# Kernel tuning notes

Measured on AMD Instinct MI355X. Metric: run time of the kernel, lower is better.

Reference implementation:

```python
"""Hybrid autoregressive decoder layer with parallel head groups (Hymba-style integration).

Each layer is two adaLN-modulated, post-normalised (DeepNorm) residual sub-layers:
  1) token mixing: one combined input projection whose columns are partitioned among
     head group A = DeepSeek sparse attention (lightning indexer, causal top-k key selection,
        gathered multi-query attention with T5 relative-position bias), and
     head group B = multi-head latent attention (low-rank q and kv, decoupled rotary key);
     group outputs are concatenated over heads and mapped by one output projection;
  2) channel mixing: gated MLP with a causal depthwise width-3 convolution on the gate
     branch between the up-projection and the SiLU.
  x <- LayerNorm(alpha * x + (1 + gate(c)) * sublayer(x * (1 + scale(c)) + shift(c)))
Inputs: x (B,S,D) f32, c (B,D) f32, positions (B,S) int32, per-layer weights stacked on a
leading DEPTH axis, rel_bias (32, A_HEADS) shared by all layers.
Output: (B,S,D).
"""
import math
import jax
import jax.numpy as jnp
from jax import lax
import numpy as np

D_MODEL = 4096
BATCH = 4
SEQ = 2048
DEPTH = 1

A_HEAD_DIM = 128
A_HEADS = D_MODEL // (2 * A_HEAD_DIM)
IDX_HEADS = 32
IDX_HEAD_DIM = 128
IDX_ROPE_DIM = 64
TOPK_MAX = 256
V_HEAD_DIM = 128
B_HEADS = D_MODEL // (2 * V_HEAD_DIM)
Q_LORA_RANK = 1024
KV_LORA_RANK = 512
QK_NOPE_DIM = 128
QK_ROPE_DIM = 64
D_FF = 11008
CONV_WIDTH = 3
REL_BUCKETS = 32
REL_MAX_DIST = 128
ROPE_THETA = 10000.0
Q_BLOCK = 128
LN_EPS = 1e-5
RMS_EPS = 1e-6
NEG_INF = -1e30
DEEPNORM_ALPHA = (2 * DEPTH) ** 0.25
DEEPNORM_BETA = (8 * DEPTH) ** -0.25
MIX_WIDTH = A_HEADS * A_HEAD_DIM + B_HEADS * V_HEAD_DIM
IN_SPLITS = (A_HEADS * A_HEAD_DIM, A_HEAD_DIM, A_HEAD_DIM,
             IDX_HEADS * IDX_HEAD_DIM, IDX_HEAD_DIM, IDX_HEADS,
             Q_LORA_RANK, KV_LORA_RANK, QK_ROPE_DIM)
IN_WIDTH = sum(IN_SPLITS)
SPLIT_POINTS = [int(v) for v in np.cumsum(IN_SPLITS)[:-1]]


def layer_norm(x, g, b):
    xf = x.astype(jnp.float32)
    mu = jnp.mean(xf, axis=-1, keepdims=True)
    var = jnp.mean(jnp.square(xf - mu), axis=-1, keepdims=True)
    y = (xf - mu) * lax.rsqrt(var + LN_EPS)
    return (y * g.astype(jnp.float32) + b.astype(jnp.float32)).astype(x.dtype)


def rms_norm(x, g):
    xf = x.astype(jnp.float32)
    y = xf * lax.rsqrt(jnp.mean(jnp.square(xf), axis=-1, keepdims=True) + RMS_EPS)
    return (y * g.astype(jnp.float32)).astype(x.dtype)


def rope(x, pos):
    half = x.shape[-1] // 2
    freqs = ROPE_THETA ** (-jnp.arange(half, dtype=jnp.float32) / half)
    ang = pos.astype(jnp.float32)[:, :, None] * freqs
    cos = jnp.cos(ang)[:, :, None, :].astype(x.dtype)
    sin = jnp.sin(ang)[:, :, None, :].astype(x.dtype)
    x1, x2 = x[..., :half], x[..., half:]
    return jnp.concatenate([x1 * cos - x2 * sin, x1 * sin + x2 * cos], axis=-1)


def rel_bucket(rel):
    n = jnp.maximum(rel, 0)
    max_exact = REL_BUCKETS // 2
    nf = jnp.maximum(n, 1).astype(jnp.float32)
    large = max_exact + (jnp.log(nf / max_exact) / math.log(REL_MAX_DIST / max_exact)
                         * (REL_BUCKETS - max_exact)).astype(jnp.int32)
    large = jnp.minimum(large, REL_BUCKETS - 1)
    return jnp.where(n < max_exact, n, large)


def dsa_attention(q, k, v, iq, ik, iw, pos, rel_bias):
    B_, S = q.shape[0], q.shape[1]
    topk = min(TOPK_MAX, S // 4)
    nope = IDX_HEAD_DIM - IDX_ROPE_DIM
    iq = jnp.concatenate([iq[..., :nope], rope(iq[..., nope:], pos)], axis=-1)
    ik_h = ik[:, :, None, :]
    ik = jnp.concatenate([ik_h[..., :nope], rope(ik_h[..., nope:], pos)], axis=-1)[:, :, 0, :]
    iw = iw * (IDX_HEADS ** -0.5)
    idx_scale = IDX_HEAD_DIM ** -0.5
    att_scale = A_HEAD_DIM ** -0.5
    key_idx = jnp.arange(S)
    gather = jax.vmap(lambda arr, ii: arr[ii])

    def block(i):
        t0 = i * Q_BLOCK
        qb = lax.dynamic_slice_in_dim(q, t0, Q_BLOCK, axis=1)
        iqb = lax.dynamic_slice_in_dim(iq, t0, Q_BLOCK, axis=1)
        iwb = lax.dynamic_slice_in_dim(iw, t0, Q_BLOCK, axis=1)
        posb = lax.dynamic_slice_in_dim(pos, t0, Q_BLOCK, axis=1)
        tq = t0 + jnp.arange(Q_BLOCK)
        causal = key_idx[None, :] <= tq[:, None]
        dots = jnp.einsum('bthd,bsd->bths', iqb, ik, preferred_element_type=jnp.float32) * idx_scale
        score = jnp.einsum('bths,bth->bts', jax.nn.relu(dots), iwb.astype(jnp.float32))
        score = jnp.where(causal[None], score, NEG_INF)
        _, sel = lax.top_k(score, topk)
        valid = sel <= tq[None, :, None]
        k_sel = gather(k, sel)
        v_sel = gather(v, sel)
        pos_sel = gather(pos, sel)
        bias = rel_bias[rel_bucket(posb[:, :, None] - pos_sel)]
        logits = jnp.einsum('bthd,btkd->bhtk', qb, k_sel, preferred_element_type=jnp.float32) * att_scale
        logits = logits + jnp.transpose(bias, (0, 3, 1, 2)).astype(jnp.float32)
        logits = jnp.where(valid[:, None], logits, NEG_INF)
        p = jax.nn.softmax(logits, axis=-1).astype(v.dtype)
        return jnp.einsum('bhtk,btkd->bthd', p, v_sel)

    out = lax.map(block, jnp.arange(S // Q_BLOCK))
    return jnp.moveaxis(out, 0, 1).reshape(B_, S, A_HEADS * A_HEAD_DIM)


def mla_attention(q_lat, kv_lat, k_rope, pos, q_norm_g, w_uq, kv_norm_g, w_ukv):
    B_, S = q_lat.shape[0], q_lat.shape[1]
    q = (rms_norm(q_lat, q_norm_g) @ w_uq).reshape(B_, S, B_HEADS, QK_NOPE_DIM + QK_ROPE_DIM)
    q = jnp.concatenate([q[..., :QK_NOPE_DIM], rope(q[..., QK_NOPE_DIM:], pos)], axis=-1)
    kv = (rms_norm(kv_lat, kv_norm_g) @ w_ukv).reshape(B_, S, B_HEADS, QK_NOPE_DIM + V_HEAD_DIM)
    k_r = jnp.broadcast_to(rope(k_rope[:, :, None, :], pos), (B_, S, B_HEADS, QK_ROPE_DIM))
    k = jnp.concatenate([kv[..., :QK_NOPE_DIM], k_r], axis=-1)
    v = kv[..., QK_NOPE_DIM:]
    scale = (QK_NOPE_DIM + QK_ROPE_DIM) ** -0.5
    key_idx = jnp.arange(S)

    def block(i):
        t0 = i * Q_BLOCK
        qb = lax.dynamic_slice_in_dim(q, t0, Q_BLOCK, axis=1)
        tq = t0 + jnp.arange(Q_BLOCK)
        logits = jnp.einsum('bthd,bshd->bhts', qb, k, preferred_element_type=jnp.float32) * scale
        logits = jnp.where((key_idx[None, :] <= tq[:, None])[None, None], logits, NEG_INF)
        p = jax.nn.softmax(logits, axis=-1).astype(v.dtype)
        return jnp.einsum('bhts,bshd->bthd', p, v)

    out = lax.map(block, jnp.arange(S // Q_BLOCK))
    return jnp.moveaxis(out, 0, 1).reshape(B_, S, B_HEADS * V_HEAD_DIM)


def causal_dwconv(h, w, b):
    S = h.shape[1]
    hp = jnp.pad(h, ((0, 0), (CONV_WIDTH - 1, 0), (0, 0)))
    out = b
    for j in range(CONV_WIDTH):
        out = out + w[j] * hp[:, j:j + S]
    return out


def conv_glu_ffn(u, w_gate, w_up, conv_w, conv_b, w_down):
    g = causal_dwconv(u @ w_gate, conv_w, conv_b)
    return (jax.nn.silu(g) * (u @ w_up)) @ w_down


def setup_inputs(seed: int = 0) -> dict:
    key = jax.random.key(seed)
    ks = jax.random.split(key, 24)
    f32 = jnp.float32
    L = DEPTH

    def nrm(k, shape, scale):
        return jax.random.normal(k, shape, f32) * scale

    x = nrm(ks[0], (BATCH, SEQ, D_MODEL), 1.0)
    c = nrm(ks[1], (BATCH, D_MODEL), 1.0)
    positions = (jax.random.randint(ks[2], (BATCH, 1), 0, 1024, dtype=jnp.int32)
                 + jnp.arange(SEQ, dtype=jnp.int32)[None, :])
    w_ada = nrm(ks[3], (L, D_MODEL, 6 * D_MODEL), 0.1 * D_MODEL ** -0.5)
    b_ada = nrm(ks[4], (L, 6 * D_MODEL), 0.01)
    col_scale = np.ones((IN_WIDTH,), np.float32)
    v_off = IN_SPLITS[0] + IN_SPLITS[1]
    col_scale[v_off:v_off + A_HEAD_DIM] = DEEPNORM_BETA
    w_in = nrm(ks[5], (L, D_MODEL, IN_WIDTH), D_MODEL ** -0.5) * jnp.asarray(col_scale)
    rel_bias = nrm(ks[6], (REL_BUCKETS, A_HEADS), 0.5)
    q_norm_g = 1.0 + nrm(ks[7], (L, Q_LORA_RANK), 0.02)
    w_uq = nrm(ks[8], (L, Q_LORA_RANK, B_HEADS * (QK_NOPE_DIM + QK_ROPE_DIM)), Q_LORA_RANK ** -0.5)
    kv_norm_g = 1.0 + nrm(ks[9], (L, KV_LORA_RANK), 0.02)
    w_uk = nrm(ks[10], (L, KV_LORA_RANK, B_HEADS, QK_NOPE_DIM), KV_LORA_RANK ** -0.5)
    w_uv = nrm(ks[11], (L, KV_LORA_RANK, B_HEADS, V_HEAD_DIM), DEEPNORM_BETA * KV_LORA_RANK ** -0.5)
    w_ukv = jnp.concatenate([w_uk, w_uv], axis=-1).reshape(L, KV_LORA_RANK, B_HEADS * (QK_NOPE_DIM + V_HEAD_DIM))
    w_o = nrm(ks[12], (L, MIX_WIDTH, D_MODEL), DEEPNORM_BETA * MIX_WIDTH ** -0.5)
    ln1_g = 1.0 + nrm(ks[13], (L, D_MODEL), 0.02)
    ln1_b = nrm(ks[14], (L, D_MODEL), 0.02)
    w_gate = nrm(ks[15], (L, D_MODEL, D_FF), D_MODEL ** -0.5)
    w_up = nrm(ks[16], (L, D_MODEL, D_FF), DEEPNORM_BETA * D_MODEL ** -0.5)
    conv_w = nrm(ks[17], (L, CONV_WIDTH, D_FF), CONV_WIDTH ** -0.5)
    conv_b = nrm(ks[18], (L, D_FF), 0.02)
    w_down = nrm(ks[19], (L, D_FF, D_MODEL), DEEPNORM_BETA * D_FF ** -0.5)
    ln2_g = 1.0 + nrm(ks[20], (L, D_MODEL), 0.02)
    ln2_b = nrm(ks[21], (L, D_MODEL), 0.02)
    return {'x': x, 'c': c, 'positions': positions, 'w_ada': w_ada, 'b_ada': b_ada,
            'w_in': w_in, 'rel_bias': rel_bias, 'q_norm_g': q_norm_g, 'w_uq': w_uq,
            'kv_norm_g': kv_norm_g, 'w_ukv': w_ukv, 'w_o': w_o, 'ln1_g': ln1_g, 'ln1_b': ln1_b,
            'w_gate': w_gate, 'w_up': w_up, 'conv_w': conv_w, 'conv_b': conv_b,
            'w_down': w_down, 'ln2_g': ln2_g, 'ln2_b': ln2_b}


def reference(x, c, positions, w_ada, b_ada, w_in, rel_bias, q_norm_g, w_uq, kv_norm_g, w_ukv,
              w_o, ln1_g, ln1_b, w_gate, w_up, conv_w, conv_b, w_down, ln2_g, ln2_b):
    B_, S = x.shape[0], x.shape[1]
    c_act = jax.nn.silu(c)
    for l in range(DEPTH):
        mod = (c_act @ w_ada[l] + b_ada[l])[:, None, :]
        sh_a, sc_a, g_a, sh_f, sc_f, g_f = jnp.split(mod, 6, axis=-1)
        u = x * (1 + sc_a) + sh_a
        a_q, a_k, a_v, i_q, i_k, i_w, b_ql, b_kvl, b_kr = jnp.split(u @ w_in[l], SPLIT_POINTS, axis=-1)
        y_a = dsa_attention(a_q.reshape(B_, S, A_HEADS, A_HEAD_DIM), a_k, a_v,
                            i_q.reshape(B_, S, IDX_HEADS, IDX_HEAD_DIM), i_k, i_w,
                            positions, rel_bias)
        y_b = mla_attention(b_ql, b_kvl, b_kr, positions, q_norm_g[l], w_uq[l], kv_norm_g[l], w_ukv[l])
        mix = jnp.concatenate([y_a, y_b], axis=-1) @ w_o[l]
        x = layer_norm(DEEPNORM_ALPHA * x + (1 + g_a) * mix, ln1_g[l], ln1_b[l])
        u = x * (1 + sc_f) + sh_f
        y = conv_glu_ffn(u, w_gate[l], w_up[l], conv_w[l], conv_b[l], w_down[l])
        x = layer_norm(DEEPNORM_ALPHA * x + (1 + g_f) * y, ln2_g[l], ln2_b[l])
    return x
```

## Files before the change

kernel.hip:

```cpp
#include <hip/hip_runtime.h>
#include <cstdio>
#include <cstdint>

namespace pg8 {
#define PG8_LAS __attribute__((address_space(3)))
typedef unsigned short bf16_t;
typedef short bf16x8 __attribute__((ext_vector_type(8)));
typedef float f32x4 __attribute__((ext_vector_type(4)));
typedef unsigned u32x4 __attribute__((ext_vector_type(4)));
constexpr int BM = 256, BK = 64, HALF = 128, HTB = HALF * BK * 2  , STAGE_BYTES = 8 * HTB, NXCD = 8, WGM = 8;

__host__ __device__ __forceinline__ int lds_byte(int r, int c) { const int st = (r >> 4) * 2 + (c >> 5), rr = r & 15, cc = c & 31, ob = rr * 64 + cc * 2; return st * 1024 + (ob ^ (((ob >> 9) & 1) << 5)); }
__host__ __device__ __forceinline__ void stage_rc(int b, int& R, int& C) { const int st = b / 1024, sb = b % 1024, swz = sb ^ (((sb >> 9) & 1) << 5); R = (st >> 1) * 16 + swz / 64; C = (st & 1) * 32 + (swz % 64) / 2; }
__host__ __device__ __forceinline__ int perm32(int rho) { const int n = rho >> 4, i = rho & 15; return 8 * (i >> 2) + 4 * n + (i & 3); }

struct Unit { int pm, pn; };
struct Gemm { const bf16_t* A; const bf16_t* Bt; int lda, K; };
typedef int i32x4 __attribute__((ext_vector_type(4)));
typedef int i32x8 __attribute__((ext_vector_type(8)));
__device__ __forceinline__ i32x8 cat8(bf16x8 lo, bf16x8 hi) { return __builtin_shufflevector(__builtin_bit_cast(i32x4, lo), __builtin_bit_cast(i32x4, hi), 0, 1, 2, 3, 4, 5, 6, 7); }

struct StaticOrder {
    int nM, nN, nwg, G, c;
    __host__ __device__ void init(int M, int N, int G_, int c_) { nM = M / BM; nN = N / BM; nwg = nM * nN; G = G_; c = c_; }
// ... 2 lines not shown
        int wgid = (int)L; { const int q = nwg / NXCD, r = nwg % NXCD, xcd = wgid % NXCD, off = wgid / NXCD; wgid = (xcd < r ? xcd * (q + 1) : r * (q + 1) + (xcd - r) * q) + off; }
        const int nig = WGM * nN, gid = wgid / nig, fm = gid * WGM, gsz = (nM - fm) < WGM ? (nM - fm) : WGM;
        u.pm = fm + ((wgid % nig) % gsz); u.pn = (wgid % nig) / gsz; return true;
    }
    __device__ __forceinline__ void a_ready(const Unit&) const {}
    __device__ __forceinline__ void done(const Unit&) const {}
};

__device__ __forceinline__ unsigned cvt_pk_bf16(float lo, float hi) { unsigned r; asm volatile("v_cvt_pk_bf16_f32 %0, %1, %2" : "=v"(r) : "v"(lo), "v"(hi)); return r; }
__device__ __forceinline__ u32x4 pack8(const f32x4 v0, const f32x4 v1) { u32x4 w; w.x = cvt_pk_bf16(v0[0], v0[1]); w.y = cvt_pk_bf16(v0[2], v0[3]); w.z = cvt_pk_bf16(v1[0], v1[1]); w.w = cvt_pk_bf16(v1[2], v1[3]); return w; }
__device__ __forceinline__ void rope8(f32x4& v0, f32x4& v1, const float* rp) {
    const f32x4 c0 = *(const f32x4*)rp, c1 = *(const f32x4*)(rp + 4);
    float a, b;
    a = v0[0] * c0[0] - v0[1] * c0[1]; b = v0[0] * c0[1] + v0[1] * c0[0]; v0[0] = a; v0[1] = b;
    a = v0[2] * c0[2] - v0[3] * c0[3]; b = v0[2] * c0[3] + v0[3] * c0[2]; v0[2] = a; v0[3] = b;
    a = v1[0] * c1[0] - v1[1] * c1[1]; b = v1[0] * c1[1] + v1[1] * c1[0]; v1[0] = a; v1[1] = b;
    a = v1[2] * c1[2] - v1[3] * c1[3]; b = v1[2] * c1[3] + v1[3] * c1[2]; v1[2] = a; v1[3] = b;
}

struct EpiPlain {
    static constexpr bool PERM = true, AFTER_DRAIN = false;
    bf16_t* O; int ldc;
    __device__ __forceinline__ void operator()(const f32x4 (&acc)[2][2][4][2], const Unit& u, int wr, int wc, int fr, int fq) const {
        const int row0 = u.pm * BM + wr * 64 + fr, col0 = u.pn * BM + wc * 32 + 8 * fq;
#pragma unroll
        for (int ai = 0; ai < 2; ++ai)
#pragma unroll
            for (int m = 0; m < 4; ++m) { bf16_t* rowp = O + (size_t)(row0 + ai * HALF + m * 16) * ldc + col0;
#pragma unroll
                for (int bj = 0; bj < 2; ++bj) *(u32x4*)(rowp + bj * HALF) = pack8(acc[ai][bj][m][0], acc[ai][bj][m][1]); }
    }
};

struct EpiProj {
    static constexpr bool PERM = true, AFTER_DRAIN = false;
    bf16_t *AQ, *AKV, *IQ, *IKX, *QL, *KVL; float *IW, *RSQQ, *RSQK; const float* ROPE;
    __device__ __forceinline__ void operator()(const f32x4 (&acc)[2][2][4][2], const Unit& u, int wr, int wc, int fr, int fq) const {
        const int pn = u.pn; bf16_t* dst; int pitch, coff, kind = 0; unsigned ropemask = 0u;
        if (pn < 8) { dst = AQ; pitch = 2048; coff = pn * 256; }
        else if (pn == 8) { dst = AKV; pitch = 256; coff = 0; }
        else if (pn < 25) { dst = IQ; pitch = 4096; coff = (pn - 9) * 256; ropemask = 0xAu; }
        else if (pn == 25) { dst = IKX; pitch = 256; coff = 0; ropemask = 0x6u; kind = 3; }
        else if (pn < 30) { dst = QL; pitch = 1024; coff = (pn - 26) * 256; kind = 1; }
        else { dst = KVL; pitch = 512; coff = (pn - 30) * 256; kind = 2; }
        const int row0 = u.pm * BM + wr * 64 + fr, lc0 = wc * 32 + 8 * fq, i0 = 16 * (wc & 1) + 4 * fq;
#pragma unroll
        for (int ai = 0; ai < 2; ++ai)
#pragma unroll
            for (int m = 0; m < 4; ++m) {
                const int row = row0 + ai * HALF + m * 16; float ss = 0.f;
#pragma unroll
                for (int bj = 0; bj < 2; ++bj) {
                    f32x4 v0 = acc[ai][bj][m][0], v1 = acc[ai][bj][m][1];
                    if (pn < 8) { v0 = v0 * (0.08838834764831845f * 1.4426950408889634f); v1 = v1 * (0.08838834764831845f * 1.4426950408889634f); }
                    if ((ropemask >> (2 * bj + (wc >> 1))) & 1u) rope8(v0, v1, ROPE + ((size_t)row * 32 + i0) * 2);
                    if (kind == 1 || kind == 2) ss += (v0[0] * v0[0] + v0[1] * v0[1]) + (v0[2] * v0[2] + v0[3] * v0[3]) + (v1[0] * v1[0] + v1[1] * v1[1]) + (v1[2] * v1[2] + v1[3] * v1[3]);
                    if (kind == 3 && bj == 1 && wc == 2) { float* iw = IW + (size_t)row * 32 + 8 * fq; *(f32x4*)iw = v0; *(f32x4*)(iw + 4) = v1; }
                    if (kind == 1 || kind == 2) {
                        int w0 = 0, w1 = 0; w0 = __builtin_amdgcn_cvt_pk_fp8_f32(v0[0], v0[1], w0, false); w0 = __builtin_amdgcn_cvt_pk_fp8_f32(v0[2], v0[3], w0, true);
                        w1 = __builtin_amdgcn_cvt_pk_fp8_f32(v1[0], v1[1], w1, false); w1 = __builtin_amdgcn_cvt_pk_fp8_f32(v1[2], v1[3], w1, true);
                        typedef unsigned u32x2 __attribute__((ext_vector_type(2)));
                        *(u32x2*)((unsigned char*)dst + (size_t)row * pitch + coff + lc0 + bj * HALF) = (u32x2){(unsigned)w0, (unsigned)w1}; }
                    else *(u32x4*)(dst + (size_t)row * pitch + coff + lc0 + bj * HALF) = pack8(v0, v1);
                }
                if (kind == 1 || kind == 2) {
                    ss += __shfl_xor(ss, 16); ss += __shfl_xor(ss, 32);
                    if (fq == 0) { if (kind == 1) RSQQ[(size_t)row * 16 + (pn - 26) * 4 + wc] = ss; else RSQK[(size_t)row * 8 + (pn - 30) * 4 + wc] = ss; }
                }
            }
    }
};

template <bool ISQ> struct EpiUp {
    static constexpr bool PERM = true, AFTER_DRAIN = false;
    bf16_t* O; int ldc; const float* RSQ; const float* ROPE;
    __device__ __forceinline__ void operator()(const f32x4 (&acc)[2][2][4][2], const Unit& u, int wr, int wc, int fr, int fq) const {
        const int row0 = u.pm * BM + wr * 64 + fr, col0 = u.pn * BM + wc * 32 + 8 * fq, i0 = 16 * (wc & 1) + 4 * fq;
#pragma unroll
        for (int ai = 0; ai < 2; ++ai)
#pragma unroll
            for (int m = 0; m < 4; ++m) {
                const int row = row0 + ai * HALF + m * 16; float rs;
                if (ISQ) { const f32x4* p = (const f32x4*)(RSQ + (size_t)row * 16); const f32x4 a = p[0], b = p[1], c = p[2], d = p[3];
                    const float s = ((a[0] + a[1]) + (a[2] + a[3])) + ((b[0] + b[1]) + (b[2] + b[3])) + ((c[0] + c[1]) + (c[2] + c[3])) + ((d[0] + d[1]) + (d[2] + d[3]));
                    rs = (0.07216878364870322f * 1.4426950408889634f / 32.0f) / sqrtf(s * (1.0f / 1024.0f) + 1e-6f); }
                else { const f32x4* p = (const f32x4*)(RSQ + (size_t)row * 8); const f32x4 a = p[0], b = p[1];
// ... 163 lines not shown
        cur = nxt; cA = nA; cB = nB; ++ui;
        if constexpr (ALIGN_EPI) { if (wr == 1) PG8_BAR; }
    }
    PG8_WAIT_V(0);
    if constexpr (!ALIGN_EPI) { if (wr == 0) PG8_BAR; }
    PG8_BAR;
    if constexpr (Epi::AFTER_DRAIN) { E.fused(acc, cur, wr, wc, fr, fq, lds, wid, lane); S.done(cur); }
#undef PG8_SA
#undef PG8_SB
#undef PG8_STAGE
#undef PG8_LDA
#undef PG8_LDB
#undef PG8_MMA
#undef PG8_WAIT_V
#undef PG8_WAIT_L
#undef PG8_BAR
#undef PG8_SCHED
}
}
constexpr int NWAVES = 8;
constexpr int BATCH = 4, SEQ = 2048, D = 4096, M = BATCH * SEQ, FF = 11008, NIN = 8192  , NGU = 2 * FF;
constexpr int N_PHASES = 11;
#ifndef DSA_NAIVE
#define DSA_NAIVE 0
#endif
#ifndef MK_ONE_LAUNCH
#define MK_ONE_LAUNCH 1
#endif
constexpr float LN_EPS = 1e-5f, ALPHA = 1.189207115002721f;

constexpr size_t MiB = 1u << 20;
constexpr size_t WS_CTL = 0, CTL_ZERO_BYTES = 1 * MiB;
constexpr size_t WS_MOD = 1 * MiB, WS_ROPE = 2 * MiB, WS_RSQQ = 4 * MiB, WS_RSQK = 4 * MiB + 512 * 1024, WS_IW = 5 * MiB, WS_VTA = 6 * MiB, WS_RS1 = 4 * MiB + 768 * 1024  ;
constexpr size_t WS_WIN = 8 * MiB, WS_WUQ = 72 * MiB, WS_WUKV = 78 * MiB, WS_WO = 82 * MiB, WS_WGU = 114 * MiB, WS_WD = 286 * MiB;
constexpr size_t WS_U = 372 * MiB, WS_AQ = 436 * MiB, WS_AKV = 468 * MiB, WS_IQ = 472 * MiB, WS_IKX = 536 * MiB, WS_QL = 540 * MiB, WS_KVL = 556 * MiB;
constexpr size_t WS_QB = 564 * MiB, WS_KV = 612 * MiB, WS_KN = 612 * MiB, WS_VT = 644 * MiB, WS_SC = 676 * MiB, WS_MIX = 740 * MiB, WS_Z1 = 804 * MiB, WS_X1 = 932 * MiB;
constexpr size_t WS_GU = 436 * MiB  , WS_H = 1060 * MiB, WS_END = 1232 * MiB;
static_assert(WS_GU + (size_t)M * NGU * 2 <= WS_X1, "GU overlay");
constexpr int CW_TMO = 0, CW_CODE = 1, CW_BAR = 4096;

constexpr int RING_OFF = 0, RING_BYTES = 131072;
constexpr int LDSCTL_OFF = 135168, MISC_OFF = LDSCTL_OFF + 320;
constexpr int LDS_BYTES = 147456;

#define GAS __attribute__((address_space(1)))
#define LAS __attribute__((address_space(3)))
typedef unsigned short bf16;
typedef unsigned v4u __attribute__((ext_vector_type(4)));
typedef unsigned v2u __attribute__((ext_vector_type(2)));
typedef float f32x4 __attribute__((ext_vector_type(4)));
typedef float f32x2 __attribute__((ext_vector_type(2)));
typedef GAS unsigned gu32;
#define RLX_AGENT __ATOMIC_RELAXED, __HIP_MEMORY_SCOPE_AGENT
#define LDS_WAIT() asm volatile("s_waitcnt lgkmcnt(0)" ::: "memory")
#define VM_WAIT() asm volatile("s_waitcnt vmcnt(0)" ::: "memory")
__device__ __forceinline__ unsigned f2bf(float f) { unsigned u = __builtin_bit_cast(unsigned, f); return (u + 0x7fffu + ((u >> 16) & 1u)) >> 16; }
__device__ __forceinline__ unsigned pk2(float lo, float hi) { return f2bf(lo) | (f2bf(hi) << 16); }
__device__ __forceinline__ float bflo(unsigned w) { return __builtin_bit_cast(float, w << 16); }
__device__ __forceinline__ float bfhi(unsigned w) { return __builtin_bit_cast(float, w & 0xffff0000u); }

#define XB_TMO      128
#define XB_XCNT(j)  (256  + 64 * (j))
#define XB_XSUB(j)  (1280 + 64 * (j))
#define XB_XGEN(j)  (2304 + 64 * (j))
#define XB_TOP      3328
#define XB_TOPGEN   3392
#define XCD_BAR_WORDS 3456
#define XB_SPIN_CAP (1u << 18)
__device__ __forceinline__ unsigned xb_ld(unsigned* p)              { return __hip_atomic_load(p, __ATOMIC_RELAXED, __HIP_MEMORY_SCOPE_AGENT); }
__device__ __forceinline__ unsigned xb_add(unsigned* p, unsigned v) { return __hip_atomic_fetch_add(p, v, __ATOMIC_RELAXED, __HIP_MEMORY_SCOPE_AGENT); }
// ... 61 lines not shown
__device__ __forceinline__ float wave_sum(float v) {
#pragma unroll
    for (int o = 1; o < 64; o <<= 1) v += __shfl_xor(v, o);
    return v;
}
__device__ __forceinline__ float wave_max(float v) {
#pragma unroll
    for (int o = 1; o < 64; o <<= 1) v = fmaxf(v, __shfl_xor(v, o));
    return v;
}
__device__ __forceinline__ int wave_isum(int v) {
#pragma unroll
    for (int o = 1; o < 64; o <<= 1) v += __shfl_xor(v, o);
    return v;
}
enum { I_X = 0, I_C, I_POS, I_WADA, I_BADA, I_WIN, I_RELB, I_QG, I_WUQ, I_KVG, I_WUKV, I_WO, I_LN1G, I_LN1B, I_WG, I_WU, I_CW, I_CB, I_WD, I_LN2G, I_LN2B };

__device__ const unsigned char BUCKET_TAB[128] = {0, 1, 2, 3, 4, 5, 6, 7, 8, 9, 10, 11, 12, 13, 14, 15, 16, 16, 16, 17, 17, 18, 18, 18, 19, 19, 19, 20, 20, 20, 20, 21, 21, 21, 21, 22, 22, 22, 22, 22, 23, 23, 23, 23, 23, 23, 24, 24, 24, 24, 24, 24, 25, 25, 25, 25, 25, 25, 25, 26, 26, 26, 26, 26, 26, 26, 26, 27, 27, 27, 27, 27, 27, 27, 27, 27, 27, 28, 28, 28, 28, 28, 28, 28, 28, 28, 28, 29, 29, 29, 29, 29, 29, 29, 29, 29, 29, 29, 29, 30, 30, 30, 30, 30, 30, 30, 30, 30, 30, 30, 30, 30, 30, 31, 31, 31, 31, 31, 31, 31, 31, 31, 31, 31, 31, 31, 31, 31};
__device__ const double ROPE_FREV[32] = {
    0.15915494309189535, 0.11934937021124886, 0.08949940160889101, 0.06711508300522726,
    0.050329212104487035, 0.03774158471741977, 0.0283021958306234, 0.02122365276477766,
    0.015915494309189534, 0.011934937021124886, 0.008949940160889102, 0.006711508300522725,
    0.005032921210448704, 0.003774158471741977, 0.00283021958306234, 0.0021223652764777662,
    0.0015915494309189536, 0.0011934937021124885, 0.0008949940160889102, 0.0006711508300522726,
    0.0005032921210448703, 0.00037741584717419774, 0.00028302195830623395, 0.0002122365276477766,
    0.00015915494309189535, 0.00011934937021124886, 8.949940160889102e-05, 6.711508300522725e-05,
    5.0329212104487035e-05, 3.774158471741978e-05, 2.8302195830623396e-05, 2.122365276477766e-05
};

__device__ __forceinline__ int colmap(int kind, int c) {
    if (kind == 0) return c;
    if (kind == 1) {
        if (c < 2304) return c;
        if (c < 6528) { const int base = (c < 6400) ? 2304 : 6400; const int r = c - base, h = r >> 7, d = r & 127;
            if (d < 64) return c; const int j = d - 64; return base + h * 128 + 64 + 2 * (j & 31) + (j >> 5); }
        if (c < 6560) return 6592 + (c - 6528);
        if (c < 7584) return 6656 + (c - 6560);
        if (c < 8096) return 7680 + (c - 7584);
        const int j = c - 8096; return 6528 + 2 * (j & 31) + (j >> 5);
    }
    if (kind == 2) { const int h = c / 192, d = c - h * 192; if (d < 128) return c; const int j = d - 128; return h * 192 + 128 + 2 * (j & 31) + (j >> 5); }
    if (kind == 3) return (c >> 7) * 256 + (c & 127);
    if (kind == 5) return (c >> 8) * 128 + (c & 127) + ((c & 128) ? 2048 : 0);
    return (c >> 7) * 256 + 128 + (c & 127);
}
constexpr int TT_IN = 32 * 64, TT_UQ = 8 * 24, TT_UKV = 4 * 32, TT_O = 32 * 32, TT_G = 32 * 86, TT_D = 86 * 32;
constexpr int TT_TOTAL = TT_IN + TT_UQ + TT_UKV + TT_O + 2 * TT_G + TT_D;
struct TJob { const float* W; const float* scale; bf16* WT; int K, N, kind, k0, n0; float f8s; };
__device__ __forceinline__ TJob tjob(const Frame& F, int t) {
    TJob j; j.scale = nullptr; j.f8s = 0.f; int nnt;
    if (t < TT_IN) { j.W = F.in[I_WIN]; j.WT = (bf16*)(F.ws + WS_WIN); j.K = 4096; j.N = 8160; j.kind = 1; nnt = 64; }
    else if ((t -= TT_IN) < TT_UQ) { j.W = F.in[I_WUQ]; j.scale = F.in[I_QG]; j.WT = (bf16*)(F.ws + WS_WUQ); j.K = 1024; j.N = 3072; j.kind = 2; j.f8s = 32.0f; nnt = 24; }
    else if ((t -= TT_UQ) < TT_UKV) { j.W = F.in[I_WUKV]; j.scale = F.in[I_KVG]; j.WT = (bf16*)(F.ws + WS_WUKV); j.K = 512; j.N = 4096; j.kind = 5; j.f8s = 16.0f; nnt = 32; }
    else if ((t -= TT_UKV) < TT_O) { j.W = F.in[I_WO]; j.WT = (bf16*)(F.ws + WS_WO); j.K = 4096; j.N = 4096; j.kind = 0; j.f8s = 128.0f; nnt = 32; }
    else if ((t -= TT_O) < TT_G) { j.W = F.in[I_WG]; j.WT = (bf16*)(F.ws + WS_WGU); j.K = 4096; j.N = FF; j.kind = 3; nnt = 86; }
    else if ((t -= TT_G) < TT_G) { j.W = F.in[I_WU]; j.WT = (bf16*)(F.ws + WS_WGU); j.K = 4096; j.N = FF; j.kind = 4; nnt = 86; }
    else { t -= TT_G; j.W = F.in[I_WD]; j.WT = (bf16*)(F.ws + WS_WD); j.K = FF; j.N = 4096; j.kind = 0; nnt = 32; }
    j.k0 = (t / nnt) * 128; j.n0 = (t % nnt) * 128; return j;
}
__device__ __forceinline__ void tr_load(const Frame& F, int t, f32x4 (&ld)[8]) {
    const TJob j = tjob(F, t); const int rsub = F.lane >> 5, c4 = F.lane & 31, n = j.n0 + 4 * c4;
#pragma unroll
    for (int i = 0; i < 8; ++i) { const int k = j.k0 + 16 * F.wave + 2 * i + rsub;
        f32x4 v = (f32x4){0.f, 0.f, 0.f, 0.f};
        if (n < j.N) v = __builtin_nontemporal_load((const f32x4*)(j.W + (size_t)k * j.N + n));
        if (j.scale) v = v * j.scale[k];
        ld[i] = v; }
}
__device__ __forceinline__ void p0_prologue(Frame& F) {
    const int g = blockIdx.x, G = F.G;
    { float* ROPE = (float*)(F.ws + WS_ROPE); const int* pos = (const int*)F.in[I_POS];
      for (int idx = g * 512 + F.tid; idx < M * 32; idx += G * 512) { const int m = idx >> 5, i = idx & 31;
          const double r = (double)pos[m] * ROPE_FREV[i]; const float fr = (float)(r - __builtin_floor(r)) * 2.0f;
          ROPE[2 * idx] = cospif(fr); ROPE[2 * idx + 1] = sinpif(fr); } }
    { v4u* z = (v4u*)((bf16*)(F.ws + WS_WIN) + (size_t)6624 * 4096);
      for (int idx = g * 512 + F.tid; idx < 32 * 4096 / 8; idx += G * 512) z[idx] = (v4u){0u, 0u, 0u, 0u}; }
    {
        LAS float* CACT = (LAS float*)F.lds; LAS float* RED = (LAS float*)(F.lds + 65536);
        for (int idx = F.tid; idx < 4 * 4096; idx += 512) { const float c = F.in[I_C][idx]; CACT[idx] = c / (1.0f + __expf(-c)); }
        __syncthreads();
        for (int it = g; it < 256; it += G) {
            const int ln = F.lane < 48 ? F.lane : 47; const float* wp = F.in[I_WADA] + (size_t)(512 * F.wave) * 24576 + it * 96 + 2 * ln;
            f32x2 acc[4];
#pragma unroll
            for (int b = 0; b < 4; ++b) acc[b] = (f32x2){0.f, 0.f};
            for (int k = 0; k < 512; k += 16) {
                f32x2 wv[16];
#pragma unroll
                for (int i = 0; i < 16; ++i) wv[i] = __builtin_nontemporal_load((const f32x2*)(wp + (size_t)(k + i) * 24576));
#pragma unroll
                for (int i = 0; i < 16; ++i)
#pragma unroll
                    for (int b = 0; b < 4; ++b) acc[b] += wv[i] * CACT[b * 4096 + 512 * F.wave + k + i];
            }
            if (F.lane < 48) {
#pragma unroll
                for (int b = 0; b < 4; ++b) *(LAS f32x2*)(RED + (F.wave * 4 + b) * 96 + 2 * F.lane) = acc[b]; }
            __syncthreads();
            if (F.tid < 384) { const int b = F.tid / 96, c = F.tid % 96; float s = F.in[I_BADA][it * 96 + c];
#pragma unroll
              for (int w = 0; w < 8; ++w) s += RED[(w * 4 + b) * 96 + c];
              ((float*)(F.ws + WS_MOD))[b * 24576 + it * 96 + c] = s; }
            __syncthreads();
        }
    }
    {
        const int tb = (int)((long)TT_TOTAL * g / G), te = (int)((long)TT_TOTAL * (g + 1) / G);
        LAS float* T = (LAS float*)F.lds;
        f32x4 ldA[8], ldB[8];
        if (tb < te) tr_load(F, tb, ldA);
        if (tb + 1 < te) tr_load(F, tb + 1, ldB);
#define TR_STEP(LD, t_) do { \
            { const int rsub = F.lane >> 5, c4 = F.lane & 31; \
              _Pragma("unroll") for (int i = 0; i < 8; ++i) { const int k = 16 * F.wave + 2 * i + rsub; *(LAS f32x4*)(T + 132 * k + ((4 * c4) ^ (4 * ((k >> 3) & 15)))) = LD[i]; } } \
            __syncthreads(); \
            const TJob j = tjob(F, (t_)); \
            if ((t_) + 2 < te) tr_load(F, (t_) + 2, LD); \
            { const int c = F.lane & 15; \
              _Pragma("unroll") for (int q = 0; q < 4; ++q) { const int n = (F.lane >> 4) + 4 * F.wave + 32 * q; const LAS float* s = T + 132 * (8 * c) + (n ^ (4 * c)); \
                  if (j.f8s != 0.f) { const float fs = j.f8s; int w0 = 0, w1 = 0; \
                      w0 = __builtin_amdgcn_cvt_pk_fp8_f32(s[0] * fs, s[132] * fs, w0, false); w0 = __builtin_amdgcn_cvt_pk_fp8_f32(s[2 * 132] * fs, s[3 * 132] * fs, w0, true); \
                      w1 = __builtin_amdgcn_cvt_pk_fp8_f32(s[4 * 132] * fs, s[5 * 132] * fs, w1, false); w1 = __builtin_amdgcn_cvt_pk_fp8_f32(s[6 * 132] * fs, s[7 * 132] * fs, w1, true); \
                      if (j.n0 + n < j.N) *(v2u*)((unsigned char*)j.WT + (size_t)colmap(j.kind, j.n0 + n) * j.K + j.k0 + 8 * c) = (v2u){(unsigned)w0, (unsigned)w1}; } \
                  else { v4u o; o.x = pk2(s[0], s[132]); o.y = pk2(s[2 * 132], s[3 * 132]); o.z = pk2(s[4 * 132], s[5 * 132]); o.w = pk2(s[6 * 132], s[7 * 132]); \
                  if (j.n0 + n < j.N) *(v4u*)(j.WT + (size_t)colmap(j.kind, j.n0 + n) * j.K + j.k0 + 8 * c) = o; } } } \
            __syncthreads(); } while (0)
        for (int t = tb; t < te; t += 2) { TR_STEP(ldA, t); if (t + 1 < te) TR_STEP(ldB, t + 1); }
#undef TR_STEP
    }
}

__device__ __forceinline__ void ln_stats(const f32x4 (&v)[16], float& mean, float& rstd) {
    float s = 0.f;
#pragma unroll
    for (int j = 0; j < 16; ++j) s += (v[j][0] + v[j][1]) + (v[j][2] + v[j][3]);
    mean = wave_sum(s) * (1.0f / D); float q = 0.f;
#pragma unroll
    for (int j = 0; j < 16; ++j) { const f32x4 d = v[j] - mean; q += (d[0] * d[0] + d[1] * d[1]) + (d[2] * d[2] + d[3] * d[3]); }
    rstd = 1.0f / sqrtf(wave_sum(q) * (1.0f / D) + LN_EPS);
}
template <int KIND> __device__ __forceinline__ void row_pass(Frame& F) {
    const float* mod = (const float*)(F.ws + WS_MOD); bf16* U = (bf16*)(F.ws + WS_U);
    LAS float* VA = (LAS float*)F.lds; LAS float* VB = VA + 4096;
    const float* src = KIND == 1 ? F.in[I_X] : (KIND == 6 ? (const float*)(F.ws + WS_Z1) : F.out);
    int cur = -1;
    for (int blk = F.vcu; blk < M / 32; blk += F.G) {
        const int bt = blk >> 6;
        if (KIND == 10 ? cur < 0 : bt != cur) {
            __syncthreads();
            const float* mb = mod + (size_t)bt * 24576; const int c = 8 * F.tid;
#pragma unroll
            for (int e = 0; e < 8; e += 4) { f32x4 va, vb;
                if (KIND == 1) { va = *(const f32x4*)(mb + 4096 + c + e) + 1.0f; vb = *(const f32x4*)(mb + c + e); }
                else if (KIND == 6) { const f32x4 s1 = *(const f32x4*)(mb + 4 * 4096 + c + e) + 1.0f; va = *(const f32x4*)(F.in[I_LN1G] + c + e) * s1; vb = *(const f32x4*)(F.in[I_LN1B] + c + e) * s1 + *(const f32x4*)(mb + 3 * 4096 + c + e); }
                else { va = *(const f32x4*)(F.in[I_LN2G] + c + e); vb = *(const f32x4*)(F.in[I_LN2B] + c + e); }
                *(LAS f32x4*)(VA + c + e) = va; *(LAS f32x4*)(VB + c + e) = vb; }
            __syncthreads(); cur = bt;
        }
#pragma unroll 1
        for (int r = 0; r < 4; ++r) { const int m = blk * 32 + 4 * F.wave + r; const char* rp = (const char*)(src + (size_t)m * D); const unsigned lo = (unsigned)F.lane * 16u;
            f32x4 v[16];
#pragma unroll
            for (int j = 0; j < 16; ++j) v[j] = KIND == 1 ? __builtin_nontemporal_load((const f32x4*)(rp + (lo + 1024u * j))) : *(const f32x4*)(rp + (lo + 1024u * j));
            float mean = 0.f, rstd = 1.f;
            if (KIND != 1) { ln_stats(v, mean, rstd); if (KIND == 6 && F.lane == 0) *(f32x2*)((float*)(F.ws + WS_RS1) + 2 * (size_t)m) = (f32x2){mean, rstd}; }
#pragma unroll
            for (int j = 0; j < 16; ++j) { const f32x4 va = *(const LAS f32x4*)(VA + 4 * F.lane + 256 * j), vb = *(const LAS f32x4*)(VB + 4 * F.lane + 256 * j);
                const f32x4 o = KIND == 1 ? v[j] * va + vb : (v[j] - mean) * rstd * va + vb;
                if (KIND == 10) *(f32x4*)((char*)(F.out + (size_t)m * D) + (lo + 1024u * j)) = o;
                else { v2u w; w.x = pk2(o[0], o[1]); w.y = pk2(o[2], o[3]); *(v2u*)((char*)(U + (size_t)m * D) + ((unsigned)F.lane * 8u + 512u * j)) = w; } } }
    }
    __syncthreads();
}
__device__ __forceinline__ void p8_hpass(Frame& F) {
    const bf16* GU = (const bf16*)(F.ws + WS_GU); bf16* H = (bf16*)(F.ws + WS_H);
    const float* cw = F.in[I_CW]; const float* cb = F.in[I_CB];
    constexpr int NCG = FF / 8, RB = 32, NITEM = NCG * (M / RB);
    for (int it = (int)blockIdx.x * 512 + F.tid; it < NITEM; it += F.G * 512) {
        const int cg = it % NCG, rb = it / NCG, c = cg * 8, m0 = rb * RB, t0 = m0 & (SEQ - 1);
        const size_t gcol = (size_t)(c >> 7) * 256 + (c & 127);
        float w0[8], w1[8], w2[8], bs[8];
#pragma unroll
        for (int e = 0; e < 8; e += 4) { const f32x4 a = *(const f32x4*)(cw + c + e), b = *(const f32x4*)(cw + FF + c + e), d = *(const f32x4*)(cw + 2 * FF + c + e), s = *(const f32x4*)(cb + c + e);
#pragma unroll
            for (int k = 0; k < 4; ++k) { w0[e + k] = a[k]; w1[e + k] = b[k]; w2[e + k] = d[k]; bs[e + k] = s[k]; } }
        v4u g1 = (v4u){0u, 0u, 0u, 0u}, g0 = (v4u){0u, 0u, 0u, 0u};
        const bf16* gp = GU + (size_t)m0 * NGU + gcol; bf16* hp = H + (size_t)m0 * FF + c;
        if (t0 >= 2) { g1 = *(const v4u*)(gp - NGU); g0 = *(const v4u*)(gp - 2 * NGU); }
#pragma unroll 1
        for (int r = 0; r < RB; r += 2) {
            v4u g2[2], up[2];
#pragma unroll
            for (int q = 0; q < 2; ++q) { g2[q] = __builtin_nontemporal_load((const v4u*)(gp + q * NGU)); up[q] = __builtin_nontemporal_load((const v4u*)(gp + q * NGU + 128)); }
#pragma unroll
            for (int q = 0; q < 2; ++q) { float o[8];
#pragma unroll
                for (int e = 0; e < 8; ++e) { const unsigned x2 = g2[q][e >> 1], x1 = g1[e >> 1], x0 = g0[e >> 1], xu = up[q][e >> 1];
                    const float a2 = (e & 1) ? bfhi(x2) : bflo(x2), a1 = (e & 1) ? bfhi(x1) : bflo(x1), a0 = (e & 1) ? bfhi(x0) : bflo(x0), uu = (e & 1) ? bfhi(xu) : bflo(xu);
                    const float gg = bs[e] + w0[e] * a0 + w1[e] * a1 + w2[e] * a2;
                    o[e] = gg / (1.0f + __expf(-gg)) * uu; }
                v4u w; w.x = pk2(o[0], o[1]); w.y = pk2(o[2], o[3]); w.z = pk2(o[4], o[5]); w.w = pk2(o[6], o[7]);
                *(v4u*)(hp + q * FF) = w;
                g0 = g1; g1 = g2[q]; }
// ... 296 lines not shown
#pragma unroll
    for (int e = 0; e < 2; ++e) { const int tok = F.tid & 63, c = (F.tid >> 6) + 8 * e; const v4u v = *(const v4u*)(AKV + (size_t)(64 * tile + tok) * 256 + 128 + 8 * c);
#pragma unroll
        for (int k = 0; k < 4; ++k) { T[(8 * c + 2 * k) * 72 + tok] = (unsigned short)(v[k] & 0xffffu); T[(8 * c + 2 * k + 1) * 72 + tok] = (unsigned short)(v[k] >> 16); } }
    __syncthreads();
    { const int d = F.tid >> 2, part = F.tid & 3; const LAS v4u* s = (const LAS v4u*)(T + d * 72 + 16 * part);
      v4u* dst = (v4u*)(VTA + (size_t)d * M + 64 * tile + 16 * part); dst[0] = s[0]; dst[1] = s[1]; }
    __syncthreads();
}

struct Args { const float* in[21]; float* out; unsigned char* ws; int ph_lo, ph_hi; };
__global__ void __launch_bounds__(NWAVES * 64, 2) skel_fwd(Args args) {
    extern __shared__ __attribute__((aligned(16))) unsigned char lds[];
    Frame F;
    F.lds = (LAS unsigned char*)lds;
    F.MISC = (volatile LAS unsigned*)(F.lds + MISC_OFF);
    F.tid = threadIdx.x; F.lane = F.tid & 63; F.wave = __builtin_amdgcn_readfirstlane(F.tid >> 6);
    F.G = gridDim.x; { const int bx = blockIdx.x; F.vcu = (F.G % 8 == 0) ? (bx % 8) * (F.G / 8) + bx / 8 : bx; }
    F.ws = args.ws; F.ctl = (gu32*)(args.ws + WS_CTL); F.out = args.out;
#pragma unroll
    for (int i = 0; i < 21; ++i) F.in[i] = args.in[i];
    for (int u = F.tid; u < (LDS_BYTES - LDSCTL_OFF) / 4; u += NWAVES * 64) ((LAS unsigned*)(F.lds + LDSCTL_OFF))[u] = 0u;
    __syncthreads();
    XcdBarrier bar; bar.bar = (unsigned*)(F.ctl + CW_BAR); bar.x = 0; bar.st = nullptr;
    const int lo = args.ph_lo, hi = args.ph_hi;
    if (hi - lo > 1) bar = xcd_barrier_post((unsigned*)(F.ctl + CW_BAR), F.MISC + 8);
#define IN(k) (lo <= (k) && (k) < hi)
#define SEAM(k) do { if (IN(k) && IN((k) + 1)) xcd_barrier(bar); } while (0)
    unsigned char* ws = args.ws;

    if (IN(0)) { p0_prologue(F); SEAM(0); }
    if (IN(1)) { row_pass<1>(F); SEAM(1); }
    if (IN(2)) {
        pg8::Gemm g{(const bf16*)(ws + WS_U), (const bf16*)(ws + WS_WIN), D, D}; pg8::StaticOrder S; S.init(M, NIN, F.G, (int)blockIdx.x);
        pg8::EpiProj E{(bf16*)(ws + WS_AQ), (bf16*)(ws + WS_AKV), (bf16*)(ws + WS_IQ), (bf16*)(ws + WS_IKX), (bf16*)(ws + WS_QL), (bf16*)(ws + WS_KVL),
                       (float*)(ws + WS_IW), (float*)(ws + WS_RSQQ), (float*)(ws + WS_RSQK), (const float*)(ws + WS_ROPE)};
        pg8::gemm_phase<pg8::EpiProj, pg8::StaticOrder, true, true>(F.lds + RING_OFF, g, S, E);
        SEAM(2);
    }
    if (IN(3)) {
        { pg8::Gemm g{(const bf16*)(ws + WS_QL), (const bf16*)(ws + WS_WUQ), 512, 512}; pg8::StaticOrder S; S.init(M, 3072, F.G, (int)blockIdx.x);
          pg8::EpiUp<true> E{(bf16*)(ws + WS_QB), 3072, (const float*)(ws + WS_RSQQ), (const float*)(ws + WS_ROPE)};
          pg8::gemm_phase<pg8::EpiUp<true>, pg8::StaticOrder, true, true, true>(F.lds + RING_OFF, g, S, E); }
        { pg8::Gemm g{(const bf16*)(ws + WS_KVL), (const bf16*)(ws + WS_WUKV), 256, 256}; pg8::StaticOrder S; S.init(M, 2048, F.G, (int)blockIdx.x);
          pg8::EpiUp<false> E{(bf16*)(ws + WS_KN), 2048, (const float*)(ws + WS_RSQK), nullptr};
          pg8::gemm_phase<pg8::EpiUp<false>, pg8::StaticOrder, true, true, true>(F.lds + RING_OFF, g, S, E); }
        { pg8::Gemm g{(const bf16*)(ws + WS_WUKV) + (size_t)2048 * 256, (const bf16*)(ws + WS_KVL), 256, 256}; pg8::StaticOrder S; S.init(2048, M, F.G, (int)blockIdx.x);
          pg8::EpiVT E{(bf16*)(ws + WS_VT), (const float*)(ws + WS_RSQK)};
          pg8::gemm_phase<pg8::EpiVT, pg8::StaticOrder, true, true, true>(F.lds + RING_OFF, g, S, E); }
        __syncthreads();
        if (blockIdx.x < 128) av_transpose(F, (int)blockIdx.x);
        for (int P = F.vcu; P < 256; P += F.G)     { const int b = P >> 6, j = P & 63; for (int k = 0; k < 2; ++k) indexer_unit(F, b, 16 * (k ? 127 - j : j)); }
        SEAM(3);
    }
    if (IN(4)) {
        for (int P = F.vcu; P < 256; P += F.G)     { const int b = P >> 6, h = (P >> 2) & 15, j = P & 3; for (int k = 0; k < 2; ++k) att::attn_unit<0>(F, b, h, 256 * (k ? 7 - j : j), 0); }
        __syncthreads();
        for (int P = F.vcu; P < 256; P += F.G)     { const int b = P >> 6, j = P & 63;
            __syncthreads();
            for (int k = 0; k < 2; ++k) att::dsa_topk(F, b, 16 * (k ? 127 - j : j), k);
            for (int k = 0; k < 2; ++k) att::attn_unit<1>(F, b, 0, 16 * (k ? 127 - j : j), k); }
        SEAM(4);
    }
    if (IN(5)) {
        pg8::Gemm g{(const bf16*)(ws + WS_MIX), (const bf16*)(ws + WS_WO), D / 2, D / 2};     pg8::StaticOrder S; S.init(M, D, F.G, (int)blockIdx.x);
        pg8::EpiZ<false, 11> E{F.in[I_X], (float*)(ws + WS_Z1), (const float*)(ws + WS_MOD) + 2 * 4096, nullptr, nullptr, nullptr};
        pg8::gemm_phase<pg8::EpiZ<false, 11>, pg8::StaticOrder, true, true, true>(F.lds + RING_OFF, g, S, E);
        SEAM(5);
    }
    if (IN(6)) { row_pass<6>(F); SEAM(6); }
// ... 43 lines not shown
```

Before: 3.263 ms.

## Split input projection GEMM into FP8 and BF16 halves by column group

Splits the combined input projection GEMM into two GEMMs. The attention-A q/kv, first indexer-q and MLA low-rank columns use FP8 operands: weights are pre-scaled by 64 and the activation is quantised in the row pass. The remaining indexer columns keep a BF16 GEMM. This roughly halves the operand bytes and raises MFMA throughput for half of the largest projection, at the cost of FP8 quantisation error on the attention inputs, an extra activation write, and a re-mapped weight layout.

```diff
diff --git a/kernel.hip b/kernel.hip
--- a/kernel.hip
+++ b/kernel.hip
@@ -58,11 +58,12 @@
     }
 };
 
-struct EpiProj {
+template <bool F8> struct EpiProj {
     static constexpr bool PERM = true, AFTER_DRAIN = false;
     bf16_t *AQ, *AKV, *IQ, *IKX, *QL, *KVL; float *IW, *RSQQ, *RSQK; const float* ROPE;
     __device__ __forceinline__ void operator()(const f32x4 (&acc)[2][2][4][2], const Unit& u, int wr, int wc, int fr, int fq) const {
-        const int pn = u.pn; bf16_t* dst; int pitch, coff, kind = 0; unsigned ropemask = 0u;
+        const int pn = F8 ? (u.pn <= 9 ? u.pn : u.pn + 16) : (u.pn < 15 ? u.pn + 10 : 25);
+        bf16_t* dst; int pitch, coff, kind = 0; unsigned ropemask = 0u;
         if (pn < 8) { dst = AQ; pitch = 2048; coff = pn * 256; }
         else if (pn == 8) { dst = AKV; pitch = 256; coff = 0; }
         else if (pn < 25) { dst = IQ; pitch = 4096; coff = (pn - 9) * 256; ropemask = 0xAu; }
@@ -78,6 +79,7 @@
 #pragma unroll
                 for (int bj = 0; bj < 2; ++bj) {
                     f32x4 v0 = acc[ai][bj][m][0], v1 = acc[ai][bj][m][1];
+                    if (F8) { v0 = v0 * (1.0f / 64.0f); v1 = v1 * (1.0f / 64.0f); }
                     if (pn < 8) { v0 = v0 * (0.08838834764831845f * 1.4426950408889634f); v1 = v1 * (0.08838834764831845f * 1.4426950408889634f); }
                     if ((ropemask >> (2 * bj + (wc >> 1))) & 1u) rope8(v0, v1, ROPE + ((size_t)row * 32 + i0) * 2);
                     if (kind == 1 || kind == 2) ss += (v0[0] * v0[0] + v0[1] * v0[1]) + (v0[2] * v0[2] + v0[3] * v0[3]) + (v1[0] * v1[0] + v1[1] * v1[1]) + (v1[2] * v1[2] + v1[3] * v1[3]);
@@ -307,10 +309,10 @@
 constexpr size_t MiB = 1u << 20;
 constexpr size_t WS_CTL = 0, CTL_ZERO_BYTES = 1 * MiB;
 constexpr size_t WS_MOD = 1 * MiB, WS_ROPE = 2 * MiB, WS_RSQQ = 4 * MiB, WS_RSQK = 4 * MiB + 512 * 1024, WS_IW = 5 * MiB, WS_VTA = 6 * MiB, WS_RS1 = 4 * MiB + 768 * 1024  ;
-constexpr size_t WS_WIN = 8 * MiB, WS_WUQ = 72 * MiB, WS_WUKV = 78 * MiB, WS_WO = 82 * MiB, WS_WGU = 114 * MiB, WS_WD = 286 * MiB;
+constexpr size_t WS_WIN = 8 * MiB  , WS_WINB = 24 * MiB  , WS_WUQ = 72 * MiB, WS_WUKV = 78 * MiB, WS_WO = 82 * MiB, WS_WGU = 114 * MiB, WS_WD = 286 * MiB;
 constexpr size_t WS_U = 372 * MiB, WS_AQ = 436 * MiB, WS_AKV = 468 * MiB, WS_IQ = 472 * MiB, WS_IKX = 536 * MiB, WS_QL = 540 * MiB, WS_KVL = 556 * MiB;
 constexpr size_t WS_QB = 564 * MiB, WS_KV = 612 * MiB, WS_KN = 612 * MiB, WS_VT = 644 * MiB, WS_SC = 676 * MiB, WS_MIX = 740 * MiB, WS_Z1 = 804 * MiB, WS_X1 = 932 * MiB;
-constexpr size_t WS_GU = 436 * MiB  , WS_H = 1060 * MiB, WS_END = 1232 * MiB;
+constexpr size_t WS_GU = 436 * MiB  , WS_H = 1060 * MiB, WS_U8 = 1232 * MiB  , WS_END = 1264 * MiB;
 static_assert(WS_GU + (size_t)M * NGU * 2 <= WS_X1, "GU overlay");
 constexpr int CW_TMO = 0, CW_CODE = 1, CW_BAR = 4096;
 
@@ -438,12 +440,13 @@
     if (kind == 0) return c;
     if (kind == 1) {
         if (c < 2304) return c;
-        if (c < 6528) { const int base = (c < 6400) ? 2304 : 6400; const int r = c - base, h = r >> 7, d = r & 127;
-            if (d < 64) return c; const int j = d - 64; return base + h * 128 + 64 + 2 * (j & 31) + (j >> 5); }
-        if (c < 6560) return 6592 + (c - 6528);
-        if (c < 7584) return 6656 + (c - 6560);
-        if (c < 8096) return 7680 + (c - 7584);
-        const int j = c - 8096; return 6528 + 2 * (j & 31) + (j >> 5);
+        if (c < 6400) { const int r = c - 2304, h = r >> 7, d = r & 127; const int dd = d < 64 ? d : 64 + 2 * ((d - 64) & 31) + ((d - 64) >> 5);
+            return h < 2 ? 2304 + h * 128 + dd : 4096 + (h - 2) * 128 + dd; }
+        if (c < 6528) { const int d = c - 6400; return 4096 + 3840 + (d < 64 ? d : 64 + 2 * ((d - 64) & 31) + ((d - 64) >> 5)); }
+        if (c < 6560) return 4096 + 3840 + 192 + (c - 6528);
+        if (c < 7584) return 2560 + (c - 6560);
+        if (c < 8096) return 3584 + (c - 7584);
+        const int j = c - 8096; return 4096 + 3840 + 128 + 2 * (j & 31) + (j >> 5);
     }
     if (kind == 2) { const int h = c / 192, d = c - h * 192; if (d < 128) return c; const int j = d - 128; return h * 192 + 128 + 2 * (j & 31) + (j >> 5); }
     if (kind == 3) return (c >> 7) * 256 + (c & 127);
@@ -479,7 +482,7 @@
       for (int idx = g * 512 + F.tid; idx < M * 32; idx += G * 512) { const int m = idx >> 5, i = idx & 31;
           const double r = (double)pos[m] * ROPE_FREV[i]; const float fr = (float)(r - __builtin_floor(r)) * 2.0f;
           ROPE[2 * idx] = cospif(fr); ROPE[2 * idx + 1] = sinpif(fr); } }
-    { v4u* z = (v4u*)((bf16*)(F.ws + WS_WIN) + (size_t)6624 * 4096);
+    { v4u* z = (v4u*)((bf16*)(F.ws + WS_WINB) + (size_t)4064 * 4096);
       for (int idx = g * 512 + F.tid; idx < 32 * 4096 / 8; idx += G * 512) z[idx] = (v4u){0u, 0u, 0u, 0u}; }
     {
         LAS float* CACT = (LAS float*)F.lds; LAS float* RED = (LAS float*)(F.lds + 65536);
@@ -524,12 +527,13 @@
             if ((t_) + 2 < te) tr_load(F, (t_) + 2, LD); \
             { const int c = F.lane & 15; \
               _Pragma("unroll") for (int q = 0; q < 4; ++q) { const int n = (F.lane >> 4) + 4 * F.wave + 32 * q; const LAS float* s = T + 132 * (8 * c) + (n ^ (4 * c)); \
-                  if (j.f8s != 0.f) { const float fs = j.f8s; int w0 = 0, w1 = 0; \
+                  int R_ = (j.n0 + n < j.N) ? colmap(j.kind, j.n0 + n) : 0; const bool f8_ = j.kind == 1 ? R_ < 4096 : j.f8s != 0.f; if (j.kind == 1 && !f8_) R_ -= 4096; \
+                  if (f8_) { const float fs = j.kind == 1 ? 64.0f : j.f8s; int w0 = 0, w1 = 0; \
                       w0 = __builtin_amdgcn_cvt_pk_fp8_f32(s[0] * fs, s[132] * fs, w0, false); w0 = __builtin_amdgcn_cvt_pk_fp8_f32(s[2 * 132] * fs, s[3 * 132] * fs, w0, true); \
                       w1 = __builtin_amdgcn_cvt_pk_fp8_f32(s[4 * 132] * fs, s[5 * 132] * fs, w1, false); w1 = __builtin_amdgcn_cvt_pk_fp8_f32(s[6 * 132] * fs, s[7 * 132] * fs, w1, true); \
-                      if (j.n0 + n < j.N) *(v2u*)((unsigned char*)j.WT + (size_t)colmap(j.kind, j.n0 + n) * j.K + j.k0 + 8 * c) = (v2u){(unsigned)w0, (unsigned)w1}; } \
+                      if (j.n0 + n < j.N) *(v2u*)((unsigned char*)j.WT + (size_t)R_ * j.K + j.k0 + 8 * c) = (v2u){(unsigned)w0, (unsigned)w1}; } \
                   else { v4u o; o.x = pk2(s[0], s[132]); o.y = pk2(s[2 * 132], s[3 * 132]); o.z = pk2(s[4 * 132], s[5 * 132]); o.w = pk2(s[6 * 132], s[7 * 132]); \
-                  if (j.n0 + n < j.N) *(v4u*)(j.WT + (size_t)colmap(j.kind, j.n0 + n) * j.K + j.k0 + 8 * c) = o; } } } \
+                  if (j.n0 + n < j.N) *(v4u*)((j.kind == 1 ? (bf16*)(F.ws + WS_WINB) : j.WT) + (size_t)R_ * j.K + j.k0 + 8 * c) = o; } } } \
             __syncthreads(); } while (0)
         for (int t = tb; t < te; t += 2) { TR_STEP(ldA, t); if (t + 1 < te) TR_STEP(ldB, t + 1); }
 #undef TR_STEP
@@ -574,7 +578,10 @@
             for (int j = 0; j < 16; ++j) { const f32x4 va = *(const LAS f32x4*)(VA + 4 * F.lane + 256 * j), vb = *(const LAS f32x4*)(VB + 4 * F.lane + 256 * j);
                 const f32x4 o = KIND == 1 ? v[j] * va + vb : (v[j] - mean) * rstd * va + vb;
                 if (KIND == 10) *(f32x4*)((char*)(F.out + (size_t)m * D) + (lo + 1024u * j)) = o;
-                else { v2u w; w.x = pk2(o[0], o[1]); w.y = pk2(o[2], o[3]); *(v2u*)((char*)(U + (size_t)m * D) + ((unsigned)F.lane * 8u + 512u * j)) = w; } } }
+                else { v2u w; w.x = pk2(o[0], o[1]); w.y = pk2(o[2], o[3]); *(v2u*)((char*)(U + (size_t)m * D) + ((unsigned)F.lane * 8u + 512u * j)) = w;
+                    if (KIND == 1) { int w8 = 0; w8 = __builtin_amdgcn_cvt_pk_fp8_f32(o[0], o[1], w8, false); w8 = __builtin_amdgcn_cvt_pk_fp8_f32(o[2], o[3], w8, true);
+                        *(unsigned*)((unsigned char*)(F.ws + WS_U8) + (size_t)m * D + ((unsigned)F.lane * 4u + 256u * j)) = (unsigned)w8; } }
+                if ((j & 3) == 3) __builtin_amdgcn_sched_barrier(0); } }
     }
     __syncthreads();
 }
@@ -937,10 +944,14 @@
     if (IN(0)) { p0_prologue(F); SEAM(0); }
     if (IN(1)) { row_pass<1>(F); SEAM(1); }
     if (IN(2)) {
-        pg8::Gemm g{(const bf16*)(ws + WS_U), (const bf16*)(ws + WS_WIN), D, D}; pg8::StaticOrder S; S.init(M, NIN, F.G, (int)blockIdx.x);
-        pg8::EpiProj E{(bf16*)(ws + WS_AQ), (bf16*)(ws + WS_AKV), (bf16*)(ws + WS_IQ), (bf16*)(ws + WS_IKX), (bf16*)(ws + WS_QL), (bf16*)(ws + WS_KVL),
+        { pg8::Gemm g{(const bf16*)(ws + WS_U8), (const bf16*)(ws + WS_WIN), D / 2, D / 2}; pg8::StaticOrder S; S.init(M, 4096, F.G, (int)blockIdx.x);
+          pg8::EpiProj<true> E{(bf16*)(ws + WS_AQ), (bf16*)(ws + WS_AKV), (bf16*)(ws + WS_IQ), (bf16*)(ws + WS_IKX), (bf16*)(ws + WS_QL), (bf16*)(ws + WS_KVL),
                        (float*)(ws + WS_IW), (float*)(ws + WS_RSQQ), (float*)(ws + WS_RSQK), (const float*)(ws + WS_ROPE)};
-        pg8::gemm_phase<pg8::EpiProj, pg8::StaticOrder, true, true>(F.lds + RING_OFF, g, S, E);
+          pg8::gemm_phase<pg8::EpiProj<true>, pg8::StaticOrder, true, true, true>(F.lds + RING_OFF, g, S, E); }
+        { pg8::Gemm g{(const bf16*)(ws + WS_U), (const bf16*)(ws + WS_WINB), D, D}; pg8::StaticOrder S; S.init(M, 4096, F.G, (int)blockIdx.x);
+          pg8::EpiProj<false> E{(bf16*)(ws + WS_AQ), (bf16*)(ws + WS_AKV), (bf16*)(ws + WS_IQ), (bf16*)(ws + WS_IKX), (bf16*)(ws + WS_QL), (bf16*)(ws + WS_KVL),
+                       (float*)(ws + WS_IW), (float*)(ws + WS_RSQQ), (float*)(ws + WS_RSQK), (const float*)(ws + WS_ROPE)};
+          pg8::gemm_phase<pg8::EpiProj<false>, pg8::StaticOrder, true, true>(F.lds + RING_OFF, g, S, E); }
         SEAM(2);
     }
     if (IN(3)) {
```

Result: no change. 3.207 ms (-1.7%).
